# Kernel tuning notes

Hardware: AMD Instinct MI355X
Metric: run time of the kernel (lower is better)

Reference implementation:

```python
"""One inference step of a 1-layer hybrid streaming encoder (Hymba-style parallel head groups: GLA + HGRN2), with a Conformer-style macaron pair of half-step SwiGLU FFNs.

Layer (pre-RMSNorm, plain residual adds):
  x = x + 1/2 * SwiGLU1(RMSNorm(x))
  h = RMSNorm(x); p = h @ w_in (one combined projection, columns partitioned over the GLA and HGRN2 head groups)
  x = x + concat(GLA(p_gla), HGRN2(p_hgrn)) @ w_out
  x = x + 1/2 * SwiGLU2(RMSNorm(x))
then one final RMSNorm.
Both mixers are per-frame causal linear recurrences S_t = diag(a_t) S_{t-1} + k_t^T v_t, o_t = q_t S_t,
evaluated chunkwise (blocks of CHUNK frames for the first-chunk group, one block of DEC_SEQ frames for the later chunk).

Inputs:
  x_prompt   (BATCH, SEQ, D_MODEL)          first SEQ frames of BATCH new streams (no history)
  x_sample   (DEC_BATCH, DEC_SEQ, D_MODEL)  next frames of DEC_BATCH running streams
  state_gla  (DEPTH, DEC_BATCH, GLA_HEADS, GLA_DK, GLA_DV)       carried GLA matrix state
  state_hgrn (DEPTH, DEC_BATCH, HG_HEADS, HG_EXPAND, HG_HEAD_DIM) carried HGRN2 expanded state
  weights (stacked over DEPTH)
Outputs (tuple):
  y_prompt          (BATCH, SEQ, D_MODEL)
  y_sample          (DEC_BATCH, DEC_SEQ, D_MODEL)
  state_gla_prompt  (DEPTH, BATCH, GLA_HEADS, GLA_DK, GLA_DV)
  state_hgrn_prompt (DEPTH, BATCH, HG_HEADS, HG_EXPAND, HG_HEAD_DIM)
  state_gla_sample  (DEPTH, DEC_BATCH, GLA_HEADS, GLA_DK, GLA_DV)
  state_hgrn_sample (DEPTH, DEC_BATCH, HG_HEADS, HG_EXPAND, HG_HEAD_DIM)
"""
import jax, jax.numpy as jnp
from jax import lax

D_MODEL = 1024
BATCH = 4
SEQ = 8192
DEPTH = 1
DEC_BATCH = 8
DEC_SEQ = 32

CHUNK = 64
GLA_HEADS = 4
GLA_DK = 64
GLA_DV = 128
GLA_GATE_RANK = 16
GLA_GATE_NORM = 16.0
HG_HEADS = 4
HG_EXPAND = 128
HG_HEAD_DIM = 128
D_FF = 2816
EPS = 1e-6
D_IN = 2 * GLA_HEADS * GLA_DK + 2 * GLA_HEADS * GLA_DV + GLA_GATE_RANK + 2 * HG_HEADS * HG_EXPAND + 2 * HG_HEADS * HG_HEAD_DIM
D_MIX = GLA_HEADS * GLA_DV + HG_HEADS * HG_HEAD_DIM


def _split_indices():
    sizes = (GLA_HEADS * GLA_DK, GLA_HEADS * GLA_DK, GLA_HEADS * GLA_DV, GLA_HEADS * GLA_DV, GLA_GATE_RANK,
             HG_HEADS * HG_EXPAND, HG_HEADS * HG_EXPAND, HG_HEADS * HG_HEAD_DIM, HG_HEADS * HG_HEAD_DIM)
    idx, acc = [], 0
    for s in sizes[:-1]:
        acc += s
        idx.append(acc)
    return idx


def _rmsnorm(x, g):
    xf = x.astype(jnp.float32)
    y = xf * lax.rsqrt(jnp.mean(xf * xf, axis=-1, keepdims=True) + EPS) * g.astype(jnp.float32)
    return y.astype(x.dtype)


def _swiglu(h, w_gate, w_up, w_down):
    return (jax.nn.silu(h @ w_gate) * (h @ w_up)) @ w_down


def _gated_head_norm(o, g, gate):
    o = o * lax.rsqrt(jnp.mean(o * o, axis=-1, keepdims=True) + EPS) * g.astype(jnp.float32)
    return o * jax.nn.silu(gate.astype(jnp.float32))


def _chunked_gated_recurrence(q, k, v, log_a, s0, L):
    """Per-frame causal S_t = diag(exp(log_a_t)) S_{t-1} + k_t^T v_t, o_t = q_t S_t, in blocks of L frames.
    q,k,log_a: (B,T,H,dk); v: (B,T,H,dv); s0: (B,H,dk,dv). Returns o (B,T,H,dv) f32, S_T (B,H,dk,dv) f32."""
    B, T, H, dk = q.shape
    dv = v.shape[-1]
    N = T // L

    def to_blocks(a):
        return a.astype(jnp.float32).reshape(B, N, L, H, a.shape[-1]).transpose(1, 0, 3, 2, 4)

    causal = jnp.tril(jnp.ones((L, L), dtype=bool))[:, :, None]

    def step(S, blk):
        qc, kc, vc, gc = blk
        b = jnp.cumsum(gc, axis=-2)
        decay = jnp.exp(jnp.where(causal, b[..., :, None, :] - b[..., None, :, :], -jnp.inf))
        scores = jnp.einsum('bhid,bhijd,bhjd->bhij', qc, decay, kc)
        o = jnp.einsum('bhid,bhde->bhie', qc * jnp.exp(b), S) + jnp.einsum('bhij,bhje->bhie', scores, vc)
        b_last = b[..., -1:, :]
        S = S * jnp.exp(b_last[..., 0, :])[..., None] + jnp.einsum('bhjd,bhje->bhde', kc * jnp.exp(b_last - b), vc)
        return S, o

    S, o = lax.scan(step, s0.astype(jnp.float32), (to_blocks(q), to_blocks(k), to_blocks(v), to_blocks(log_a)))
    o = o.transpose(1, 0, 3, 2, 4).reshape(B, T, H, dv)
    return o, S


def _mixer(h, w_in, gla_gate_up, gla_gate_bias, gla_onorm, hg_onorm, lb, s_gla, s_hg, L):
    B, T, _ = h.shape
    proj = h @ w_in
    gq, gk, gv, gr, gd, hq, hf, hi, hgate = jnp.split(proj, _split_indices(), axis=-1)
    gla_log_a = jax.nn.log_sigmoid((gd @ gla_gate_up + gla_gate_bias).astype(jnp.float32)) / GLA_GATE_NORM
    q = gq.reshape(B, T, GLA_HEADS, GLA_DK) * (GLA_DK ** -0.5)
    k = gk.reshape(B, T, GLA_HEADS, GLA_DK)
    v = gv.reshape(B, T, GLA_HEADS, GLA_DV)
    o_gla, s_gla_new = _chunked_gated_recurrence(q, k, v, gla_log_a.reshape(B, T, GLA_HEADS, GLA_DK), s_gla, L)
    o_gla = _gated_head_norm(o_gla, gla_onorm, gr.reshape(B, T, GLA_HEADS, GLA_DV))
    z = hf.astype(jnp.float32).reshape(B, T, HG_HEADS, HG_EXPAND)
    lb = lb.reshape(HG_HEADS, HG_EXPAND)
    f = lb + (1.0 - lb) * jax.nn.sigmoid(z)
    hk = (1.0 - lb) * jax.nn.sigmoid(-z)
    hqs = jax.nn.silu(hq.astype(jnp.float32)).reshape(B, T, HG_HEADS, HG_EXPAND)
    hv = hi.reshape(B, T, HG_HEADS, HG_HEAD_DIM)
    o_hg, s_hg_new = _chunked_gated_recurrence(hqs, hk, hv, jnp.log(f), s_hg, L)
    o_hg = _gated_head_norm(o_hg, hg_onorm, hgate.reshape(B, T, HG_HEADS, HG_HEAD_DIM))
    o = jnp.concatenate([o_gla.reshape(B, T, -1), o_hg.reshape(B, T, -1)], axis=-1)
    return o.astype(h.dtype), s_gla_new, s_hg_new


def _trunk(x, s_gla, s_hg, L, params, lb_all):
    (norm_ffn1, ffn1_w_gate, ffn1_w_up, ffn1_w_down, norm_mix, w_in, gla_gate_up, gla_gate_bias,
     gla_onorm, hg_onorm, w_out, norm_ffn2, ffn2_w_gate, ffn2_w_up, ffn2_w_down, norm_final) = params
    new_gla, new_hg = [], []
    for l in range(DEPTH):
        x = x + 0.5 * _swiglu(_rmsnorm(x, norm_ffn1[l]), ffn1_w_gate[l], ffn1_w_up[l], ffn1_w_down[l])
        mix, sg, sh = _mixer(_rmsnorm(x, norm_mix[l]), w_in[l], gla_gate_up[l], gla_gate_bias[l],
                             gla_onorm[l], hg_onorm[l], lb_all[l], s_gla[l], s_hg[l], L)
        x = x + mix @ w_out[l]
        x = x + 0.5 * _swiglu(_rmsnorm(x, norm_ffn2[l]), ffn2_w_gate[l], ffn2_w_up[l], ffn2_w_down[l])
        new_gla.append(sg)
        new_hg.append(sh)
    return _rmsnorm(x, norm_final), jnp.stack(new_gla), jnp.stack(new_hg)


def setup_inputs(seed: int = 0) -> dict:
    key = jax.random.key(seed)
    ks = jax.random.split(key, 24)
    f32 = jnp.float32
    nrm = lambda k, shape, s: jax.random.normal(k, shape, f32) * s
    gain = lambda k, shape: 1.0 + 0.01 * jax.random.normal(k, shape, f32)
    return {
        "x_prompt": nrm(ks[0], (BATCH, SEQ, D_MODEL), 1.0),
        "x_sample": nrm(ks[1], (DEC_BATCH, DEC_SEQ, D_MODEL), 1.0),
        "state_gla": nrm(ks[2], (DEPTH, DEC_BATCH, GLA_HEADS, GLA_DK, GLA_DV), 1.0),
        "state_hgrn": nrm(ks[3], (DEPTH, DEC_BATCH, HG_HEADS, HG_EXPAND, HG_HEAD_DIM), 1.0),
        "norm_ffn1": gain(ks[4], (DEPTH, D_MODEL)),
        "ffn1_w_gate": nrm(ks[5], (DEPTH, D_MODEL, D_FF), D_MODEL ** -0.5),
        "ffn1_w_up": nrm(ks[6], (DEPTH, D_MODEL, D_FF), D_MODEL ** -0.5),
        "ffn1_w_down": nrm(ks[7], (DEPTH, D_FF, D_MODEL), D_FF ** -0.5),
        "norm_mix": gain(ks[8], (DEPTH, D_MODEL)),
        "w_in": nrm(ks[9], (DEPTH, D_MODEL, D_IN), D_MODEL ** -0.5),
        "gla_gate_up": nrm(ks[10], (DEPTH, GLA_GATE_RANK, GLA_HEADS * GLA_DK), GLA_GATE_RANK ** -0.5),
        "gla_gate_bias": nrm(ks[11], (DEPTH, GLA_HEADS * GLA_DK), 0.01),
        "gla_onorm": gain(ks[12], (DEPTH, GLA_DV)),
        "hg_lower_bound_logits": nrm(ks[13], (DEPTH + 1, HG_HEADS * HG_EXPAND), 0.1),
        "hg_onorm": gain(ks[14], (DEPTH, HG_HEAD_DIM)),
        "w_out": nrm(ks[15], (DEPTH, D_MIX, D_MODEL), D_MIX ** -0.5),
        "norm_ffn2": gain(ks[16], (DEPTH, D_MODEL)),
        "ffn2_w_gate": nrm(ks[17], (DEPTH, D_MODEL, D_FF), D_MODEL ** -0.5),
        "ffn2_w_up": nrm(ks[18], (DEPTH, D_MODEL, D_FF), D_MODEL ** -0.5),
        "ffn2_w_down": nrm(ks[19], (DEPTH, D_FF, D_MODEL), D_FF ** -0.5),
        "norm_final": gain(ks[20], (D_MODEL,)),
    }


def reference(x_prompt, x_sample, state_gla, state_hgrn, norm_ffn1, ffn1_w_gate, ffn1_w_up, ffn1_w_down,
              norm_mix, w_in, gla_gate_up, gla_gate_bias, gla_onorm, hg_lower_bound_logits, hg_onorm, w_out,
              norm_ffn2, ffn2_w_gate, ffn2_w_up, ffn2_w_down, norm_final):
    params = (norm_ffn1, ffn1_w_gate, ffn1_w_up, ffn1_w_down, norm_mix, w_in, gla_gate_up, gla_gate_bias,
              gla_onorm, hg_onorm, w_out, norm_ffn2, ffn2_w_gate, ffn2_w_up, ffn2_w_down, norm_final)
    lb_all = jnp.cumsum(jax.nn.softmax(hg_lower_bound_logits.astype(jnp.float32), axis=0), axis=0)
    Bp = x_prompt.shape[0]
    zero_gla = jnp.zeros((DEPTH, Bp, GLA_HEADS, GLA_DK, GLA_DV), jnp.float32)
    zero_hg = jnp.zeros((DEPTH, Bp, HG_HEADS, HG_EXPAND, HG_HEAD_DIM), jnp.float32)
    L_prompt = min(CHUNK, x_prompt.shape[1])
    y_prompt, gla_p, hg_p = _trunk(x_prompt, zero_gla, zero_hg, L_prompt, params, lb_all)
    y_sample, gla_s, hg_s = _trunk(x_sample, state_gla, state_hgrn, x_sample.shape[1], params, lb_all)
    sd_g, sd_h = state_gla.dtype, state_hgrn.dtype
    return (y_prompt, y_sample, gla_p.astype(sd_g), hg_p.astype(sd_h), gla_s.astype(sd_g), hg_s.astype(sd_h))
```

## Files before the change

kernel.hip:

```cpp
#include <hip/hip_runtime.h>
#include <hip/hip_cooperative_groups.h>
#include <cstdio>
#include <cstdint>
namespace cg = cooperative_groups;
namespace pg8 {
#define PG8_LAS __attribute__((address_space(3)))
typedef unsigned short bf16_t;
typedef short bf16x8 __attribute__((ext_vector_type(8)));
typedef float f32x4 __attribute__((ext_vector_type(4)));
typedef unsigned u32x4 __attribute__((ext_vector_type(4)));
constexpr int BM = 256, BK = 64, HALF = 128, HTB = HALF * BK * 2  , STAGE_BYTES = 8 * HTB, NXCD = 8, WGM = 8;

__host__ __device__ __forceinline__ int lds_byte(int r, int c) { const int st = (r >> 4) * 2 + (c >> 5), rr = r & 15, cc = c & 31, ob = rr * 64 + cc * 2; return st * 1024 + (ob ^ (((ob >> 9) & 1) << 5)); }
__host__ __device__ __forceinline__ void stage_rc(int b, int& R, int& C) { const int st = b / 1024, sb = b % 1024, swz = sb ^ (((sb >> 9) & 1) << 5); R = (st >> 1) * 16 + swz / 64; C = (st & 1) * 32 + (swz % 64) / 2; }
__host__ __device__ __forceinline__ int perm32(int rho) { const int n = rho >> 4, i = rho & 15; return 8 * (i >> 2) + 4 * n + (i & 3); }

struct Unit { int pm, pn; };
struct Gemm { const bf16_t* A; const bf16_t* Bt; int M, N, K; };

struct StaticOrder {
    int nM, nN, nwg, G, c;
    __host__ __device__ void init(int M, int N, int G_, int c_) { nM = M / BM; nN = N / BM; nwg = nM * nN; G = G_; c = c_; }
    __host__ __device__ bool next(int i, Unit& u) const {
        const long L = (long)i * G + c; if (L >= nwg) return false;
// ... 341 lines not shown
        }
#pragma unroll
        for (int m = 0; m < 4; ++m) O[m] = (f32x4){0.f, 0.f, 0.f, 0.f};
#pragma unroll
        for (int s = 0; s < L::NKS; ++s) {
            const f32x4 ea = *(RLAS f32x4*)(lds + L::OFF_E + (32 * s + 4 * g) * 4), eb = *(RLAS f32x4*)(lds + L::OFF_E + (32 * s + 16 + 4 * g) * 4);
            const f32x4 sa = S[2 * s] * ea, sb = S[2 * s + 1] * eb;
            u32x4 sp; sp.x = pkbf(sa[0], sa[1]); sp.y = pkbf(sa[2], sa[3]); sp.z = pkbf(sb[0], sb[1]); sp.w = pkbf(sb[2], sb[3]);
            const bf16x8 sf = __builtin_bit_cast(bf16x8, sp);
#pragma unroll
            for (int m = 0; m < 4; ++m) {
                const s16x4 qlo = *(RLAS s16x4*)(lds + L::OFF_Q + (16 * m + r) * L::PK + (32 * s + 4 * g) * 2), qhi = *(RLAS s16x4*)(lds + L::OFF_Q + (16 * m + r) * L::PK + (32 * s + 16 + 4 * g) * 2);
                const bf16x8 qf = __builtin_shufflevector(qlo, qhi, 0, 1, 2, 3, 4, 5, 6, 7);
                O[m] = __builtin_amdgcn_mfma_f32_16x16x32_bf16(qf, sf, O[m], 0, 0, 0);
            }
        }
        REC_BAR();
    }
    const bf16x8 vf0 = tr_frag(lds + L::OFF_V, L::PV, 0, e0, lane), vf1 = tr_frag(lds + L::OFF_V, L::PV, 32, e0, lane);
    if (DO_OUT) {
#pragma unroll
        for (int m = 0; m < 4; ++m) {
            const bf16x8 p0 = *(RLAS bf16x8*)(lds + L::OFF_P + (16 * m + r) * L::PP + (8 * g) * 2), p1 = *(RLAS bf16x8*)(lds + L::OFF_P + (16 * m + r) * L::PP + (32 + 8 * g) * 2);
            O[m] = __builtin_amdgcn_mfma_f32_16x16x32_bf16(p0, vf0, O[m], 0, 0, 0);
            O[m] = __builtin_amdgcn_mfma_f32_16x16x32_bf16(p1, vf1, O[m], 0, 0, 0);
        }
    }
#pragma unroll
    for (int dt = 0; dt < L::NDT; ++dt) {
        const f32x4 dv = *(RLAS f32x4*)(lds + L::OFF_D + (16 * dt + 4 * g) * 4);
        const bf16x8 k0 = tr_frag(lds + L::OFF_KH, L::PK, 0, 16 * dt, lane), k1 = tr_frag(lds + L::OFF_KH, L::PK, 32, 16 * dt, lane);
        f32x4 acc = S[dt] * dv;
        acc = __builtin_amdgcn_mfma_f32_16x16x32_bf16(k0, vf0, acc, 0, 0, 0);
        acc = __builtin_amdgcn_mfma_f32_16x16x32_bf16(k1, vf1, acc, 0, 0, 0);
        S[dt] = acc;
    }
    if (DO_OUT) {
#pragma unroll
        for (int m = 0; m < 4; ++m)
#pragma unroll
            for (int ii = 0; ii < 4; ++ii) *(RLAS float*)(lds + L::OFF_O + (16 * m + 4 * g + ii) * L::PO + (e0 + r) * 4) = O[m][ii];
        REC_BAR();
        const int orow = tid >> 3, oc = (tid & 7) * 16;
        f32x4 ov[4]; float ss = 0.f;
#pragma unroll
        for (int c = 0; c < 4; ++c) { ov[c] = *(RLAS f32x4*)(lds + L::OFF_O + orow * L::PO + (oc + 4 * c) * 4); ss += (ov[c][0] * ov[c][0] + ov[c][1] * ov[c][1]) + (ov[c][2] * ov[c][2] + ov[c][3] * ov[c][3]); }
        ss += __shfl_xor(ss, 1); ss += __shfl_xor(ss, 2); ss += __shfl_xor(ss, 4);
        const float rs = rsqrtf(ss * (1.0f / 128.0f) + R_EPS);
        if (orow < tvalid) {
            const size_t row = row0 + orow;
            const unsigned gw[8] = {w.g0.x, w.g0.y, w.g0.z, w.g0.w, w.g1.x, w.g1.y, w.g1.z, w.g1.w};
            unsigned ow[8];
#pragma unroll
            for (int c = 0; c < 8; ++c) {
                const float ga = bflo(gw[c]), gb = bfhi(gw[c]);
                const float oa = ov[c >> 1][(c & 1) * 2] * rs * io.onorm[oc + 2 * c] * (ga * __builtin_amdgcn_rcpf(1.f + __expf(-ga)));
                const float ob = ov[c >> 1][(c & 1) * 2 + 1] * rs * io.onorm[oc + 2 * c + 1] * (gb * __builtin_amdgcn_rcpf(1.f + __expf(-gb)));
                ow[c] = pkbf(oa, ob);
            }
            u32x4* op = (u32x4*)(io.MIX + row * DM + io.ooff + oc);
            op[0] = (u32x4){ow[0], ow[1], ow[2], ow[3]}; op[1] = (u32x4){ow[4], ow[5], ow[6], ow[7]};
        }
    } else {
        REC_BAR();
    }
}

template <int NDT> __device__ __forceinline__ void load_state(f32x4 (&S)[NDT], const float* mem) {
    const int tid_ = otid(), lane = tid_ & 63, wave = tid_ >> 6, r = lane & 15, g = lane >> 4;
#pragma unroll
    for (int dt = 0; dt < NDT; ++dt)
#pragma unroll
        for (int i = 0; i < 4; ++i) S[dt][i] = mem ? mem[(16 * dt + 4 * g + i) * 128 + 16 * wave + r] : 0.f;
}
template <int NDT> __device__ __forceinline__ void store_state(const f32x4 (&S)[NDT], float* mem) {
    const int tid_ = otid(), lane = tid_ & 63, wave = tid_ >> 6, r = lane & 15, g = lane >> 4;
#pragma unroll
    for (int dt = 0; dt < NDT; ++dt)
#pragma unroll
        for (int i = 0; i < 4; ++i) mem[(16 * dt + 4 * g + i) * 128 + 16 * wave + r] = S[dt][i];
}

struct RecArgs {
    const bf16* P; const float* GA; bf16* MIX; const float* lbl; const float* gla_onorm; const float* hg_onorm;
    const float* st_gla_in; const float* st_hg_in; float* ST; float* DT; float* out_sgp; float* out_shp; float* out_sgs; float* out_shs;
};
constexpr int SC_TOK = 256, NCH = SC_TOK / 64, NSC = 8192 / SC_TOK, ST_PER = 4 * 64 * 128 + 4 * 128 * 128, DT_PER = 4 * 64 + 4 * 128;

template <int DK, bool HG> __device__ __forceinline__ HeadIo make_io(const RecArgs& a, int h) {
    HeadIo io; io.P = a.P; io.GA = a.GA; io.MIX = a.MIX;
    if (HG) { io.qoff = 1536 + h * 128; io.koff = 2048 + h * 128; io.voff = 2560 + h * 128; io.goff = 3072 + h * 128; io.ooff = 512 + h * 128; io.gaoff = 0; io.onorm = a.hg_onorm;
        const int d = 2 * (otid() % (DK / 2)); const float l0 = a.lbl[h * 128 + d], l1 = a.lbl[512 + h * 128 + d], m0 = a.lbl[h * 128 + d + 1], m1 = a.lbl[512 + h * 128 + d + 1];
        io.lb0 = 1.0f / (1.0f + __expf(l1 - l0)); io.lb1 = 1.0f / (1.0f + __expf(m1 - m0)); }
    else { io.qoff = h * 64; io.koff = 256 + h * 64; io.voff = 512 + h * 128; io.goff = 1024 + h * 128; io.ooff = h * 128; io.gaoff = h * 64; io.onorm = a.gla_onorm; io.lb0 = 0.f; io.lb1 = 0.f; }
    return io;
}

template <int DK, bool HG> __device__ __forceinline__ void r1_unit(RLAS unsigned char* lds, const RecArgs& a, int seq, int sc, int h) {
    const HeadIo io = make_io<DK, HG>(a, h);
    f32x4 S[DK / 16]; load_state<DK / 16>(S, nullptr); float dtot = 1.f;
    const size_t rb = (size_t)seq * 8192 + sc * SC_TOK;
    Raw<DK, HG, false> cur, nxt; load_raw<DK, HG, false>(io, rb, 64, cur);
#pragma unroll 1
    for (int c = 0; c < NCH; ++c) { if (c + 1 < NCH) load_raw<DK, HG, false>(io, rb + (c + 1) * 64, 64, nxt); chunk<DK, HG, false>(lds, io, cur, rb + c * 64, 64, S, dtot); cur = nxt; }
    const size_t u = (size_t)seq * NSC + sc;
    store_state<DK / 16>(S, a.ST + u * ST_PER + (HG ? 32768 + h * 16384 : h * 8192));
    { const int t_ = otid(); if (t_ < DK) a.DT[u * DT_PER + (HG ? 256 + h * 128 : h * 64) + t_] = dtot; }
}
template <int DK, bool HG> __device__ __forceinline__ void r3_unit(RLAS unsigned char* lds, const RecArgs& a, int seq, int sc, int h) {
    const HeadIo io = make_io<DK, HG>(a, h);
    const size_t u = (size_t)seq * NSC + sc;
    f32x4 S[DK / 16]; load_state<DK / 16>(S, a.ST + u * ST_PER + (HG ? 32768 + h * 16384 : h * 8192)); float dtot = 1.f;
    const size_t rb = (size_t)seq * 8192 + sc * SC_TOK;
    Raw<DK, HG, true> cur, nxt; load_raw<DK, HG, true>(io, rb, 64, cur);
#pragma unroll 1
    for (int c = 0; c < NCH; ++c) { if (c + 1 < NCH) load_raw<DK, HG, true>(io, rb + (c + 1) * 64, 64, nxt); chunk<DK, HG, true>(lds, io, cur, rb + c * 64, 64, S, dtot); cur = nxt; }
    if (sc == NSC - 1) store_state<DK / 16>(S, (HG ? a.out_shp : a.out_sgp) + (size_t)(seq * 4 + h) * DK * 128);
}
template <int DK, bool HG> __device__ __forceinline__ void rs_unit(RLAS unsigned char* lds, const RecArgs& a, int seq, int h) {
    const HeadIo io = make_io<DK, HG>(a, h);
    f32x4 S[DK / 16]; load_state<DK / 16>(S, (HG ? a.st_hg_in : a.st_gla_in) + (size_t)(seq * 4 + h) * DK * 128); float dtot = 1.f;
    Raw<DK, HG, true> cur; load_raw<DK, HG, true>(io, (size_t)32768 + seq * 32, 32, cur);
    chunk<DK, HG, true>(lds, io, cur, (size_t)32768 + seq * 32, 32, S, dtot);
    store_state<DK / 16>(S, (HG ? a.out_shs : a.out_sgs) + (size_t)(seq * 4 + h) * DK * 128);
}
__device__ __forceinline__ void decode_unit(int u, int& scidx, int& head) { scidx = u >> 3; head = ((u & 7) + 4 * ((u >> 8) & 1)) & 7; }

__device__ __forceinline__ void phase_r1(RLAS unsigned char* lds, const RecArgs& a, int G, int bx) {
    for (int u = bx; u < 4 * NSC * 8; u += G) { int scidx, head; decode_unit(u, scidx, head); const int seq = scidx / NSC, sc = scidx % NSC;
        if (sc == NSC - 1) continue;
        if (head < 4) r1_unit<64, false>(lds, a, seq, sc, head); else r1_unit<128, true>(lds, a, seq, sc, head - 4); }
}
__device__ __forceinline__ void phase_r2(const RecArgs& a, int gtid, int NGT) {
    for (int idx = gtid; idx < 4 * ST_PER; idx += NGT) {
        const int seq = idx / ST_PER, off = idx % ST_PER; int dti;
        if (off < 32768) dti = (off / 8192) * 64 + (off % 8192) / 128; else { const int o2 = off - 32768; dti = 256 + (o2 / 16384) * 128 + (o2 % 16384) / 128; }
        float x = 0.f;
        for (int s0 = 0; s0 < NSC; s0 += 8) {
            float tmp[8], dd[8];
#pragma unroll
            for (int j = 0; j < 8; ++j) { const size_t u = (size_t)seq * NSC + s0 + j; const bool has = (s0 + j) < NSC - 1; tmp[j] = has ? a.ST[u * ST_PER + off] : 0.f; dd[j] = has ? a.DT[u * DT_PER + dti] : 0.f; }
#pragma unroll
            for (int j = 0; j < 8; ++j) { const size_t u = (size_t)seq * NSC + s0 + j; a.ST[u * ST_PER + off] = x; x = dd[j] * x + tmp[j]; }
        }
    }
}
__device__ __forceinline__ void phase_r3(RLAS unsigned char* lds, const RecArgs& a, int G, int bx) {
    for (int u = bx; u < 4 * NSC * 8; u += G) { int scidx, head; decode_unit(u, scidx, head); const int seq = scidx / NSC, sc = scidx % NSC;
        if (head < 4) r3_unit<64, false>(lds, a, seq, sc, head); else r3_unit<128, true>(lds, a, seq, sc, head - 4); }
    for (int u = bx; u < 64; u += G) { const int seq = u >> 3, head = u & 7;
        if (head < 4) rs_unit<64, false>(lds, a, seq, head); else rs_unit<128, true>(lds, a, seq, head - 4); }
}
}
#define GAS __attribute__((address_space(1)))
#define LAS __attribute__((address_space(3)))
typedef unsigned short bf16;
typedef unsigned v4u __attribute__((ext_vector_type(4)));
typedef float f32x4 __attribute__((ext_vector_type(4)));
constexpr int NWAVES = 8;
constexpr int D = 1024, FF = 2816, MP = 32768, MS = 256, M = MP + MS, PW = 3584, NIN = 3840, DINSRC = 3600;
constexpr float EPS = 1e-6f;
constexpr size_t MiB = 1u << 20;
constexpr size_t WS_SSQ = 0, SSQ_STRIDE = (size_t)M * 4;
constexpr size_t WS_WGU1 = 1 * MiB, WS_WD1 = 12 * MiB, WS_WIN = 18 * MiB, WS_WO = 26 * MiB, WS_WGU2 = 28 * MiB, WS_WD2 = 39 * MiB;
constexpr size_t WS_XB = 45 * MiB, WS_MIX = 110 * MiB, WS_P = 175 * MiB, WS_HID = WS_P, WS_GA = 401 * MiB, WS_ST = 434 * MiB, WS_DT = 483 * MiB, WS_DUMMY = 484 * MiB, WS_END = 512 * MiB;
static_assert(WS_P + (size_t)M * PW * 2 <= WS_GA && WS_GA + (size_t)M * 256 * 4 <= WS_ST && WS_XB + (size_t)M * D * 2 <= WS_MIX && WS_MIX + (size_t)M * D * 2 <= WS_P, "ws map");
constexpr size_t O_Y = 0, O_SGP = (size_t)M * D, O_SHP = O_SGP + 4 * 4 * 64 * 128, O_SGS = O_SHP + 4 * 4 * 128 * 128, O_SHS = O_SGS + 8 * 4 * 64 * 128, O_END = O_SHS + 8 * 4 * 128 * 128;
constexpr int LDS_BYTES = 147456;

__device__ __forceinline__ unsigned f2bf(float f) { unsigned u = __builtin_bit_cast(unsigned, f); return (u + 0x7fffu + ((u >> 16) & 1u)) >> 16; }
__device__ __forceinline__ unsigned pk2(float lo, float hi) { return f2bf(lo) | (f2bf(hi) << 16); }
__device__ __forceinline__ float bf2f(bf16 b) { return __builtin_bit_cast(float, (unsigned)b << 16); }
#define LDS_WAIT() asm volatile("s_waitcnt lgkmcnt(0)" ::: "memory")

#ifndef DUPMASK
#define DUPMASK 0
#endif
struct Args { const float* in[21]; float* out; unsigned char* ws; int ph_lo, ph_hi, dup, pad; };
typedef const Args __attribute__((address_space(4))) CArgs;

__device__ __forceinline__ float wave_sum(float v) {
#pragma unroll
    for (int o = 1; o < 64; o <<= 1) v += __shfl_xor(v, o);
    return v;
}
__device__ __forceinline__ void tr_item(const float* W, int ldw, int src_col0, int k0, const float* gain, bf16* WT, int K, int dst_row0, LAS float* scr, int lane) {
    float w[32];
    const float* wp = W + (size_t)(k0 + (lane >> 5)) * ldw + src_col0 + (lane & 31);
#pragma unroll
    for (int i = 0; i < 32; ++i) w[i] = __builtin_nontemporal_load(wp + (size_t)(2 * i) * ldw);
    if (gain) {
#pragma unroll
        for (int i = 0; i < 32; ++i) w[i] *= gain[k0 + 2 * i + (lane >> 5)];
    }
#pragma unroll
    for (int i = 0; i < 32; ++i) scr[(2 * i + (lane >> 5)) * 33 + (lane & 31)] = w[i];
    LDS_WAIT(); asm volatile("" ::: "memory");
    const int c = lane & 7;
#pragma unroll
    for (int j = 0; j < 4; ++j) { const int n = (lane >> 3) + 8 * j; const LAS float* s = scr + (8 * c) * 33 + n;
        v4u o; o.x = pk2(s[0 * 33], s[1 * 33]); o.y = pk2(s[2 * 33], s[3 * 33]); o.z = pk2(s[4 * 33], s[5 * 33]); o.w = pk2(s[6 * 33], s[7 * 33]);
        *(v4u*)(WT + (size_t)(dst_row0 + n) * K + k0 + 8 * c) = o; }
    LDS_WAIT(); asm volatile("" ::: "memory");
}
__device__ __forceinline__ void weff_item(const float* Win, const float* up, int n0, int k0, const float* gain, bf16* WT, LAS float* scr, int lane) {
    float upr[16];
#pragma unroll
    for (int r = 0; r < 16; ++r) upr[r] = up[r * 256 + n0 + (lane & 31)];
#pragma unroll 4
    for (int i = 0; i < 32; ++i) { const int kk = 2 * i + (lane >> 5); const float* wr = Win + (size_t)(k0 + kk) * DINSRC + 1536; float s = 0.f;
#pragma unroll
        for (int r = 0; r < 16; ++r) s += wr[r] * upr[r];
        scr[kk * 33 + (lane & 31)] = s * gain[k0 + kk]; }
    LDS_WAIT(); asm volatile("" ::: "memory");
    const int c = lane & 7;
#pragma unroll
    for (int j = 0; j < 4; ++j) { const int n = (lane >> 3) + 8 * j; const LAS float* s = scr + (8 * c) * 33 + n;
        v4u o; o.x = pk2(s[0 * 33], s[1 * 33]); o.y = pk2(s[2 * 33], s[3 * 33]); o.z = pk2(s[4 * 33], s[5 * 33]); o.w = pk2(s[6 * 33], s[7 * 33]);
        *(v4u*)(WT + (size_t)(3584 + n0 + n) * 1024 + k0 + 8 * c) = o; }
    LDS_WAIT(); asm volatile("" ::: "memory");
}
__device__ __forceinline__ void gu_item(int r, const float* wg, const float* wu, const float* gain, bf16* WT, LAS float* scr, int lane) {
    const int kb = r / 176, nb = r % 176, dst = 32 * nb, tile = dst >> 8, j = dst & 255;
    const float* W = (j < 128) ? wg : wu; const int src = tile * 128 + (j & 127);
    tr_item(W, FF, src, 64 * kb, gain, WT, D, dst, scr, lane);
}

__device__ __forceinline__ int opaque_tid() { int t = threadIdx.x; asm volatile("" : "+v"(t)); return t; }
__device__ __forceinline__ void p0_prologue(CArgs& a, LAS unsigned char* lds, int G, int bx) {
    const int tid = opaque_tid(), lane = tid & 63, wave = __builtin_amdgcn_readfirstlane(tid >> 6);
    const int gw = bx * NWAVES + wave, NGW = G * NWAVES, gtid = bx * (NWAVES * 64) + tid, NGT = G * NWAVES * 64;
    LAS float* scr = (LAS float*)(lds + wave * 16384);
    unsigned char* ws = a.ws;
    constexpr int I_GU = 16 * 176, I_D = 44 * 32, I_IN = 16 * 112, I_EFF = 16 * 8, I_O = 16 * 32;
    constexpr int NITEMS = 2 * I_GU + 2 * I_D + I_IN + I_EFF + I_O;
    for (int it = gw; it < NITEMS; it += NGW) {
        int r = it; asm volatile("" : "+s"(ws));
        if (r < I_GU) { gu_item(r, a.in[5], a.in[6], a.in[4], (bf16*)(ws + WS_WGU1), scr, lane); continue; } r -= I_GU;
        if (r < I_D) { tr_item(a.in[7], D, 32 * (r % 32), 64 * (r / 32), nullptr, (bf16*)(ws + WS_WD1), FF, 32 * (r % 32), scr, lane); continue; } r -= I_D;
        if (r < I_IN) { const int kb = r / 112, nb = r % 112, dst = 32 * nb, src = dst < 1536 ? dst : dst + 16;
            tr_item(a.in[9], DINSRC, src, 64 * kb, a.in[8], (bf16*)(ws + WS_WIN), D, dst, scr, lane); continue; } r -= I_IN;
        if (r < I_EFF) { weff_item(a.in[9], a.in[10], 32 * (r % 8), 64 * (r / 8), a.in[8], (bf16*)(ws + WS_WIN), scr, lane); continue; } r -= I_EFF;
        if (r < I_O) { tr_item(a.in[15], D, 32 * (r % 32), 64 * (r / 32), nullptr, (bf16*)(ws + WS_WO), D, 32 * (r % 32), scr, lane); continue; } r -= I_O;
        if (r < I_GU) { gu_item(r, a.in[17], a.in[18], a.in[16], (bf16*)(ws + WS_WGU2), scr, lane); continue; } r -= I_GU;
        tr_item(a.in[19], D, 32 * (r % 32), 64 * (r / 32), nullptr, (bf16*)(ws + WS_WD2), FF, 32 * (r % 32), scr, lane);
    }
    float* ssq1 = (float*)(ws + WS_SSQ); bf16* XB = (bf16*)(ws + WS_XB);
    for (int m0 = 2 * gw; m0 < M; m0 += 2 * NGW) {
        f32x4 v[2][4]; float s[2];
#pragma unroll
        for (int h = 0; h < 2; ++h) { const int m = m0 + h;
            const float* xrow = (m < MP) ? a.in[0] + (size_t)m * D : a.in[1] + (size_t)(m - MP) * D;
            const f32x4* xr = (const f32x4*)xrow + lane;
#pragma unroll
            for (int j = 0; j < 4; ++j) v[h][j] = __builtin_nontemporal_load(xr + 64 * j); }
#pragma unroll
        for (int h = 0; h < 2; ++h) { const int m = m0 + h; float ss = 0.f;
#pragma unroll
            for (int j = 0; j < 4; ++j) ss += (v[h][j].x * v[h][j].x + v[h][j].y * v[h][j].y) + (v[h][j].z * v[h][j].z + v[h][j].w * v[h][j].w);
            s[h] = wave_sum(ss);
            unsigned long long* o8 = (unsigned long long*)(XB + (size_t)m * D) + lane;
#pragma unroll
            for (int j = 0; j < 4; ++j) o8[64 * j] = (unsigned long long)pk2(v[h][j].x, v[h][j].y) | ((unsigned long long)pk2(v[h][j].z, v[h][j].w) << 32);
            if (lane == 0) ssq1[m] = s[h]; }
    }
    for (int i = gtid; i < 3 * M; i += NGT) ssq1[M + i] = 0.f;
}

__device__ __forceinline__ void p8_final(CArgs& a, int G, int bx) {
    const int tid = opaque_tid(), lane = tid & 63, wave = __builtin_amdgcn_readfirstlane(tid >> 6);
    const int gw = bx * NWAVES + wave, NGW = G * NWAVES;
    const float* ssq4 = (const float*)(a.ws + WS_SSQ) + 3 * (size_t)M; const bf16* XB = (const bf16*)(a.ws + WS_XB);
    const f32x4* g = (const f32x4*)a.in[20] + 2 * lane;
    f32x4 gv[2][2];
#pragma unroll
    for (int j = 0; j < 2; ++j) { gv[j][0] = g[128 * j]; gv[j][1] = g[128 * j + 1]; }
    for (int m0 = 2 * gw; m0 < M; m0 += 2 * NGW) {
        v4u xv[2][2];
#pragma unroll
        for (int h = 0; h < 2; ++h)
#pragma unroll
            for (int j = 0; j < 2; ++j) xv[h][j] = __builtin_nontemporal_load((const v4u*)(XB + (size_t)(m0 + h) * D) + lane + 64 * j);
#pragma unroll
        for (int h = 0; h < 2; ++h) { const float rs = rsqrtf(ssq4[m0 + h] * (1.0f / 1024.0f) + EPS); f32x4* yr = (f32x4*)(a.out + (size_t)(m0 + h) * D) + 2 * lane;
#pragma unroll
            for (int j = 0; j < 2; ++j) { const v4u x = xv[h][j];
                const f32x4 lo = {__builtin_bit_cast(float, x.x << 16), __builtin_bit_cast(float, x.x & 0xffff0000u), __builtin_bit_cast(float, x.y << 16), __builtin_bit_cast(float, x.y & 0xffff0000u)};
                const f32x4 hi = {__builtin_bit_cast(float, x.z << 16), __builtin_bit_cast(float, x.z & 0xffff0000u), __builtin_bit_cast(float, x.w << 16), __builtin_bit_cast(float, x.w & 0xffff0000u)};
                __builtin_nontemporal_store(lo * rs * gv[j][0], yr + 128 * j); __builtin_nontemporal_store(hi * rs * gv[j][1], yr + 128 * j + 1); } }
    }
}

__device__ __forceinline__ CArgs& kargs() { CArgs* p = (CArgs*)__builtin_amdgcn_kernarg_segment_ptr(); asm volatile("" : "+s"(p)); return *p; }
__global__ void __launch_bounds__(NWAVES * 64, 2) mega_fwd(Args args_unused) {
    extern __shared__ __attribute__((aligned(16))) unsigned char lds_raw[];
    cg::grid_group grid = cg::this_grid();
    LAS unsigned char* lds = (LAS unsigned char*)lds_raw;
    const int G = gridDim.x, bx = blockIdx.x;
    const int lo = kargs().ph_lo, hi = kargs().ph_hi, dup = kargs().dup;
#define IN(k) (lo <= (k) && (k) < hi)
#define BOTH(k) (IN(k) && IN((k) + 1))
#define GRID_BAR() grid.sync()
#define REP(k) for (int rep_ = ((dup >> (k)) & 1); rep_ >= 0; --rep_)
#define SSQ(a, i) ((float*)((a).ws + WS_SSQ) + (size_t)(i) * M)

    if (IN(0)) REP(0) { p0_prologue(kargs(), lds, G, bx); if (BOTH(0)) GRID_BAR(); }
    if (IN(1)) REP(1) {
        CArgs& a = kargs(); unsigned char* ws = a.ws;
        pg8::Gemm g{(const bf16*)(ws + WS_XB), (const bf16*)(ws + WS_WGU1), M, 2 * FF, D}; pg8::StaticOrder S; S.init(M, 2 * FF, G, bx);
        pg8::EpiUp E{(bf16*)(ws + WS_HID), FF, SSQ(a, 0)};
        pg8::gemm_phase<pg8::EpiUp, pg8::StaticOrder, true, true>(lds, g, S, E);
        if (BOTH(1)) GRID_BAR();
    }
    if (IN(2)) REP(2) {
        CArgs& a = kargs(); unsigned char* ws = a.ws;
        pg8::Gemm g{(const bf16*)(ws + WS_HID), (const bf16*)(ws + WS_WD1), M, D, FF}; pg8::StaticOrder S; S.init(M, D, G, bx);
        pg8::EpiRes E{a.in[0], a.in[1], MP / 256, (bf16*)(ws + WS_XB), rep_ ? (float*)(ws + WS_DUMMY) : SSQ(a, 1), rep_ ? 0.f : 0.5f};
        pg8::gemm_phase<pg8::EpiRes, pg8::StaticOrder, true, true>(lds, g, S, E);
        if (BOTH(2)) GRID_BAR();
    }
    if (IN(3)) REP(3) {
        CArgs& a = kargs(); unsigned char* ws = a.ws;
        pg8::Gemm g{(const bf16*)(ws + WS_XB), (const bf16*)(ws + WS_WIN), M, NIN, D}; pg8::StaticOrder S; S.init(M, NIN, G, bx);
        pg8::EpiWin E{(bf16*)(ws + WS_P), (float*)(ws + WS_GA), SSQ(a, 1), a.in[11]};
        pg8::gemm_phase<pg8::EpiWin, pg8::StaticOrder, true, true>(lds, g, S, E);
        if (BOTH(3)) GRID_BAR();
    }
#define MAKE_RA(a) rec::RecArgs ra{(const bf16*)((a).ws + WS_P), (const float*)((a).ws + WS_GA), (bf16*)((a).ws + WS_MIX), (a).in[13], (a).in[12], (a).in[14], (a).in[2], (a).in[3], \
                        (float*)((a).ws + WS_ST), (float*)((a).ws + WS_DT), (a).out + O_SGP, (a).out + O_SHP, (a).out + O_SGS, (a).out + O_SHS}
    if (IN(4)) REP(4) { CArgs& a = kargs(); MAKE_RA(a); rec::phase_r1(lds, ra, G, bx); if (BOTH(4)) GRID_BAR(); }
    if (IN(5)) { CArgs& a = kargs(); MAKE_RA(a); rec::phase_r2(ra, bx * (NWAVES * 64) + opaque_tid(), G * NWAVES * 64); if (BOTH(5)) GRID_BAR(); }
    if (IN(6)) REP(6) { CArgs& a = kargs(); MAKE_RA(a); rec::phase_r3(lds, ra, G, bx); if (BOTH(6)) GRID_BAR(); }
    if (IN(7)) REP(7) {
        CArgs& a = kargs(); unsigned char* ws = a.ws;
        pg8::Gemm g{(const bf16*)(ws + WS_MIX), (const bf16*)(ws + WS_WO), M, D, D}; pg8::StaticOrder S; S.init(M, D, G, bx);
        pg8::EpiRes E{nullptr, nullptr, 1 << 30, (bf16*)(ws + WS_XB), rep_ ? (float*)(ws + WS_DUMMY) : SSQ(a, 2), rep_ ? 0.f : 1.0f};
        pg8::gemm_phase<pg8::EpiRes, pg8::StaticOrder, true, true>(lds, g, S, E);
        if (BOTH(7)) GRID_BAR();
    }
    if (IN(8)) REP(8) {
        CArgs& a = kargs(); unsigned char* ws = a.ws;
        pg8::Gemm g{(const bf16*)(ws + WS_XB), (const bf16*)(ws + WS_WGU2), M, 2 * FF, D}; pg8::StaticOrder S; S.init(M, 2 * FF, G, bx);
        pg8::EpiUp E{(bf16*)(ws + WS_HID), FF, SSQ(a, 2)};
        pg8::gemm_phase<pg8::EpiUp, pg8::StaticOrder, true, true>(lds, g, S, E);
        if (BOTH(8)) GRID_BAR();
    }
    if (IN(9)) REP(9) {
        CArgs& a = kargs(); unsigned char* ws = a.ws;
        pg8::Gemm g{(const bf16*)(ws + WS_HID), (const bf16*)(ws + WS_WD2), M, D, FF}; pg8::StaticOrder S; S.init(M, D, G, bx);
        pg8::EpiRes E{nullptr, nullptr, 1 << 30, (bf16*)(ws + WS_XB), rep_ ? (float*)(ws + WS_DUMMY) : SSQ(a, 3), rep_ ? 0.f : 0.5f};
        pg8::gemm_phase<pg8::EpiRes, pg8::StaticOrder, true, true>(lds, g, S, E);
        if (BOTH(9)) GRID_BAR();
    }
    if (IN(10)) p8_final(kargs(), G, bx);
#undef IN
#undef BOTH
}

extern "C" void kernel_launch(void* const* d_in, const int* in_sizes, int n_in, void* d_out, int out_size, void* d_ws, size_t ws_size, hipStream_t stream) {
    static int grid = 0;
    if (grid == 0) {
        if (n_in != 21 || out_size != (int)O_END || ws_size < WS_END) { fprintf(stderr, "kernel_launch: unexpected sizes n_in %d out %d ws %zu\n", n_in, out_size, ws_size); grid = -1; return; }
        int dev = 0, cus = 0, per_cu = 0;
        (void)hipGetDevice(&dev); (void)hipDeviceGetAttribute(&cus, hipDeviceAttributeMultiprocessorCount, dev);
        if (hipFuncSetAttribute((const void*)mega_fwd, hipFuncAttributeMaxDynamicSharedMemorySize, LDS_BYTES) != hipSuccess) { fprintf(stderr, "hipFuncSetAttribute failed\n"); grid = -1; return; }
        if (hipOccupancyMaxActiveBlocksPerMultiprocessor(&per_cu, (const void*)mega_fwd, NWAVES * 64, LDS_BYTES) != hipSuccess || per_cu < 1) { fprintf(stderr, "occupancy query: %d\n", per_cu); per_cu = 1; }
        (void)hipGetLastError();
        grid = cus * per_cu;
    }
    if (grid < 0) return;
    Args a{};
    for (int i = 0; i < 21; ++i) a.in[i] = (const float*)d_in[i];
    a.out = (float*)d_out; a.ws = (unsigned char*)d_ws;
    a.ph_lo = 0; a.ph_hi = 11; a.dup = DUPMASK;
    void* kargs[] = {&a};
    hipError_t e = hipLaunchCooperativeKernel((const void*)mega_fwd, dim3(grid), dim3(NWAVES * 64), kargs, LDS_BYTES, stream);
    if (e != hipSuccess) fprintf(stderr, "cooperative launch failed: %s (grid %d)\n", hipGetErrorString(e), grid);
}
```

Before: 2.006 ms.

## Split decode-token rows out of big GEMMs into narrow skinny-GEMM units

Each GEMM phase previously covered M = prompt + sample rows, which adds an extra 256-row tile band for the 256 sample tokens. The big tiled GEMM now handles only the prompt rows. The sample rows are computed by a new skinny-M MFMA routine that splits N into narrow 16/32-column slices spread across blocks, each with its own epilogue (SwiGLU, residual+ssq, w_in activations). The aim is to make the decode tail finish faster, at the cost of duplicated epilogue logic and a separate per-wave LDS staging path.

```diff
diff --git a/kernel.hip b/kernel.hip
--- a/kernel.hip
+++ b/kernel.hip
@@ -517,6 +517,109 @@
         if (head < 4) rs_unit<64, false>(lds, a, seq, head); else rs_unit<128, true>(lds, a, seq, head - 4); }
 }
 }
+namespace sg {
+typedef unsigned short bf16;
+typedef short bf16x8 __attribute__((ext_vector_type(8)));
+typedef float f32x4 __attribute__((ext_vector_type(4)));
+typedef unsigned u32x2 __attribute__((ext_vector_type(2)));
+typedef unsigned u32x4 __attribute__((ext_vector_type(4)));
+__device__ __forceinline__ int otid() { int t = threadIdx.x; asm volatile("" : "+v"(t)); return t; }
+__device__ __forceinline__ unsigned pkbf(float lo, float hi) { return rec::pkbf(lo, hi); }
+__device__ __forceinline__ float silu_f(float g) { return g * __builtin_amdgcn_rcpf(1.0f + __expf(-g)); }
+
+constexpr int SPITCH = 272, WREG = 64 * SPITCH;
+template <int NT, class Epi>
+__device__ __forceinline__ void unit(__attribute__((address_space(3))) unsigned char* lds, const bf16* A, int K, const bf16* bt0, const bf16* bt1, const Epi& E) {
+    typedef __attribute__((address_space(3))) unsigned char* lptr;
+    const int tid = otid(), lane = tid & 63, wave = tid >> 6, r = lane & 15, g = lane >> 4;
+    constexpr int NL = 8 + 4 * NT;
+    const lptr img = lds + wave * WREG;
+    const bf16* gp[NL];
+#pragma unroll
+    for (int j = 0; j < NL; ++j) { const int row = 4 * j + g;
+        const bf16* base = (j < 8) ? A + (size_t)(32 * wave + row) * K : (j < 12 ? bt0 + (size_t)(row - 32) * K : bt1 + (size_t)(row - 48) * K);
+        gp[j] = base + 8 * r; }
+    const lptr wp = img + g * SPITCH + 16 * r;
+    f32x4 acc[2][NT];
+#pragma unroll
+    for (int mt = 0; mt < 2; ++mt)
+#pragma unroll
+        for (int nt = 0; nt < NT; ++nt) acc[mt][nt] = (f32x4){0.f, 0.f, 0.f, 0.f};
+    u32x4 st[NL];
+    const int nb = K / 128;
+#pragma unroll
+    for (int j = 0; j < NL; ++j) st[j] = *(const u32x4*)(gp[j]);
+#pragma unroll 1
+    for (int b = 0; b < nb; ++b) {
+#pragma unroll
+        for (int j = 0; j < NL; ++j) *(__attribute__((address_space(3))) u32x4*)(wp + 4 * j * SPITCH) = st[j];
+        if (b + 1 < nb) {
+#pragma unroll
+            for (int j = 0; j < NL; ++j) st[j] = *(const u32x4*)(gp[j] + (size_t)(b + 1) * 128);
+        }
+        asm volatile("s_waitcnt lgkmcnt(0)" ::: "memory");
+#pragma unroll
+        for (int u = 0; u < 4; ++u) {
+            bf16x8 af[2], bfr[NT];
+#pragma unroll
+            for (int mt = 0; mt < 2; ++mt) af[mt] = *(const __attribute__((address_space(3))) bf16x8*)(img + (16 * mt + r) * SPITCH + (4 * u + g) * 16);
+#pragma unroll
+            for (int nt = 0; nt < NT; ++nt) bfr[nt] = *(const __attribute__((address_space(3))) bf16x8*)(img + (32 + 16 * nt + r) * SPITCH + (4 * u + g) * 16);
+#pragma unroll
+            for (int mt = 0; mt < 2; ++mt)
+#pragma unroll
+                for (int nt = 0; nt < NT; ++nt) acc[mt][nt] = __builtin_amdgcn_mfma_f32_16x16x32_bf16(bfr[nt], af[mt], acc[mt][nt], 0, 0, 0);
+        }
+        asm volatile("s_waitcnt lgkmcnt(0)" ::: "memory");
+    }
+    E(acc, wave, r, g);
+}
+
+struct EpiUpS {
+    bf16* H; int ldh; const float* ssq; int hc0;
+    __device__ __forceinline__ void operator()(const f32x4 (&acc)[2][2], int wave, int r, int g) const {
+#pragma unroll
+        for (int mt = 0; mt < 2; ++mt) { const int row = 32 * wave + 16 * mt + r; const float rs = rsqrtf(ssq[row] * (1.0f / 1024.0f) + 1e-6f);
+            float h[4];
+#pragma unroll
+            for (int i = 0; i < 4; ++i) h[i] = silu_f(acc[mt][0][i] * rs) * (acc[mt][1][i] * rs);
+            *(u32x2*)(H + (size_t)row * ldh + hc0 + 4 * g) = (u32x2){pkbf(h[0], h[1]), pkbf(h[2], h[3])}; }
+    }
+};
+struct EpiResS {
+    const float* xf; bf16* xb; float* ssq; float scale; int c0;
+    __device__ __forceinline__ void operator()(const f32x4 (&acc)[2][1], int wave, int r, int g) const {
+#pragma unroll
+        for (int mt = 0; mt < 2; ++mt) { const int row = 32 * wave + 16 * mt + r; const size_t off = (size_t)row * 1024 + c0 + 4 * g; f32x4 res;
+            if (xf) res = *(const f32x4*)(xf + off);
+            else { const u32x2 rb = *(const u32x2*)(xb + off); res = (f32x4){__builtin_bit_cast(float, rb.x << 16), __builtin_bit_cast(float, rb.x & 0xffff0000u), __builtin_bit_cast(float, rb.y << 16), __builtin_bit_cast(float, rb.y & 0xffff0000u)}; }
+            const f32x4 v = res + acc[mt][0] * scale;
+            float s = (v[0] * v[0] + v[1] * v[1]) + (v[2] * v[2] + v[3] * v[3]);
+            s += __shfl_xor(s, 16); s += __shfl_xor(s, 32);
+            if (g == 0) __hip_atomic_fetch_add(ssq + row, s, __ATOMIC_RELAXED, __HIP_MEMORY_SCOPE_AGENT);
+            *(u32x2*)(xb + off) = (u32x2){pkbf(v[0], v[1]), pkbf(v[2], v[3])}; }
+    }
+};
+struct EpiWinS {
+    bf16* P; float* GA; const float* ssq; const float* gbias; int c0;
+    __device__ __forceinline__ void operator()(const f32x4 (&acc)[2][2], int wave, int r, int g) const {
+        const int pn = c0 >> 8;
+#pragma unroll
+        for (int mt = 0; mt < 2; ++mt) { const int row = 32 * wave + 16 * mt + r; const float rs = rsqrtf(ssq[row] * (1.0f / 1024.0f) + 1e-6f);
+#pragma unroll
+            for (int nt = 0; nt < 2; ++nt) { const int col = c0 + 16 * nt + 4 * g; f32x4 v = acc[mt][nt] * rs;
+                if (pn == 14) { const int tc = col & 255; f32x4 o;
+#pragma unroll
+                    for (int i = 0; i < 4; ++i) { const float x = v[i] + gbias[tc + i]; const float ls = fminf(x, 0.f) - __logf(1.0f + __expf(-fabsf(x))); o[i] = __expf(ls * 0.0625f); }
+                    *(f32x4*)(GA + (size_t)row * 256 + tc) = o;
+                } else {
+                    if (pn == 0) v = v * 0.125f;
+                    else if (pn == 6 || pn == 7) { v[0] = silu_f(v[0]); v[1] = silu_f(v[1]); v[2] = silu_f(v[2]); v[3] = silu_f(v[3]); }
+                    *(u32x2*)(P + (size_t)row * 3584 + col) = (u32x2){pkbf(v[0], v[1]), pkbf(v[2], v[3])};
+                } } }
+    }
+};
+}
 #define GAS __attribute__((address_space(1)))
 #define LAS __attribute__((address_space(3)))
 typedef unsigned short bf16;
@@ -672,23 +775,29 @@
     if (IN(0)) REP(0) { p0_prologue(kargs(), lds, G, bx); if (BOTH(0)) GRID_BAR(); }
     if (IN(1)) REP(1) {
         CArgs& a = kargs(); unsigned char* ws = a.ws;
-        pg8::Gemm g{(const bf16*)(ws + WS_XB), (const bf16*)(ws + WS_WGU1), M, 2 * FF, D}; pg8::StaticOrder S; S.init(M, 2 * FF, G, bx);
+        pg8::Gemm g{(const bf16*)(ws + WS_XB), (const bf16*)(ws + WS_WGU1), MP, 2 * FF, D}; pg8::StaticOrder S; S.init(MP, 2 * FF, G, bx);
         pg8::EpiUp E{(bf16*)(ws + WS_HID), FF, SSQ(a, 0)};
         pg8::gemm_phase<pg8::EpiUp, pg8::StaticOrder, true, true>(lds, g, S, E);
+        for (int u = bx; u < FF / 16; u += G) { const int hc0 = 16 * u; const bf16* W = (const bf16*)(ws + WS_WGU1) + (size_t)((hc0 >> 7) * 256 + (hc0 & 127)) * D;
+            sg::EpiUpS Es{(bf16*)(ws + WS_HID) + (size_t)MP * FF, FF, SSQ(a, 0) + MP, hc0}; sg::unit<2>(lds, (const bf16*)(ws + WS_XB) + (size_t)MP * D, D, W, W + (size_t)128 * D, Es); }
         if (BOTH(1)) GRID_BAR();
     }
     if (IN(2)) REP(2) {
         CArgs& a = kargs(); unsigned char* ws = a.ws;
-        pg8::Gemm g{(const bf16*)(ws + WS_HID), (const bf16*)(ws + WS_WD1), M, D, FF}; pg8::StaticOrder S; S.init(M, D, G, bx);
+        pg8::Gemm g{(const bf16*)(ws + WS_HID), (const bf16*)(ws + WS_WD1), MP, D, FF}; pg8::StaticOrder S; S.init(MP, D, G, bx);
         pg8::EpiRes E{a.in[0], a.in[1], MP / 256, (bf16*)(ws + WS_XB), rep_ ? (float*)(ws + WS_DUMMY) : SSQ(a, 1), rep_ ? 0.f : 0.5f};
         pg8::gemm_phase<pg8::EpiRes, pg8::StaticOrder, true, true>(lds, g, S, E);
+        for (int u = bx; u < D / 16; u += G) { const int c0 = 16 * u; const bf16* W = (const bf16*)(ws + WS_WD1) + (size_t)c0 * FF;
+            sg::EpiResS Es{a.in[1], (bf16*)(ws + WS_XB) + (size_t)MP * D, (rep_ ? (float*)(ws + WS_DUMMY) : SSQ(a, 1)) + MP, rep_ ? 0.f : 0.5f, c0}; sg::unit<1>(lds, (const bf16*)(ws + WS_HID) + (size_t)MP * FF, FF, W, W, Es); }
         if (BOTH(2)) GRID_BAR();
     }
     if (IN(3)) REP(3) {
         CArgs& a = kargs(); unsigned char* ws = a.ws;
-        pg8::Gemm g{(const bf16*)(ws + WS_XB), (const bf16*)(ws + WS_WIN), M, NIN, D}; pg8::StaticOrder S; S.init(M, NIN, G, bx);
+        pg8::Gemm g{(const bf16*)(ws + WS_XB), (const bf16*)(ws + WS_WIN), MP, NIN, D}; pg8::StaticOrder S; S.init(MP, NIN, G, bx);
         pg8::EpiWin E{(bf16*)(ws + WS_P), (float*)(ws + WS_GA), SSQ(a, 1), a.in[11]};
         pg8::gemm_phase<pg8::EpiWin, pg8::StaticOrder, true, true>(lds, g, S, E);
+        for (int u = (bx + G / 2) % G; u < NIN / 32; u += G) { const int c0 = 32 * u; const bf16* W = (const bf16*)(ws + WS_WIN) + (size_t)c0 * D;
+            sg::EpiWinS Es{(bf16*)(ws + WS_P) + (size_t)MP * PW, (float*)(ws + WS_GA) + (size_t)MP * 256, SSQ(a, 1) + MP, a.in[11], c0}; sg::unit<2>(lds, (const bf16*)(ws + WS_XB) + (size_t)MP * D, D, W, W + (size_t)16 * D, Es); }
         if (BOTH(3)) GRID_BAR();
     }
 #define MAKE_RA(a) rec::RecArgs ra{(const bf16*)((a).ws + WS_P), (const float*)((a).ws + WS_GA), (bf16*)((a).ws + WS_MIX), (a).in[13], (a).in[12], (a).in[14], (a).in[2], (a).in[3], \
@@ -698,23 +807,29 @@
     if (IN(6)) REP(6) { CArgs& a = kargs(); MAKE_RA(a); rec::phase_r3(lds, ra, G, bx); if (BOTH(6)) GRID_BAR(); }
     if (IN(7)) REP(7) {
         CArgs& a = kargs(); unsigned char* ws = a.ws;
-        pg8::Gemm g{(const bf16*)(ws + WS_MIX), (const bf16*)(ws + WS_WO), M, D, D}; pg8::StaticOrder S; S.init(M, D, G, bx);
+        pg8::Gemm g{(const bf16*)(ws + WS_MIX), (const bf16*)(ws + WS_WO), MP, D, D}; pg8::StaticOrder S; S.init(MP, D, G, bx);
         pg8::EpiRes E{nullptr, nullptr, 1 << 30, (bf16*)(ws + WS_XB), rep_ ? (float*)(ws + WS_DUMMY) : SSQ(a, 2), rep_ ? 0.f : 1.0f};
         pg8::gemm_phase<pg8::EpiRes, pg8::StaticOrder, true, true>(lds, g, S, E);
+        for (int u = bx; u < D / 16; u += G) { const int c0 = 16 * u; const bf16* W = (const bf16*)(ws + WS_WO) + (size_t)c0 * D;
+            sg::EpiResS Es{nullptr, (bf16*)(ws + WS_XB) + (size_t)MP * D, (rep_ ? (float*)(ws + WS_DUMMY) : SSQ(a, 2)) + MP, rep_ ? 0.f : 1.0f, c0}; sg::unit<1>(lds, (const bf16*)(ws + WS_MIX) + (size_t)MP * D, D, W, W, Es); }
         if (BOTH(7)) GRID_BAR();
     }
     if (IN(8)) REP(8) {
         CArgs& a = kargs(); unsigned char* ws = a.ws;
-        pg8::Gemm g{(const bf16*)(ws + WS_XB), (const bf16*)(ws + WS_WGU2), M, 2 * FF, D}; pg8::StaticOrder S; S.init(M, 2 * FF, G, bx);
+        pg8::Gemm g{(const bf16*)(ws + WS_XB), (const bf16*)(ws + WS_WGU2), MP, 2 * FF, D}; pg8::StaticOrder S; S.init(MP, 2 * FF, G, bx);
         pg8::EpiUp E{(bf16*)(ws + WS_HID), FF, SSQ(a, 2)};
         pg8::gemm_phase<pg8::EpiUp, pg8::StaticOrder, true, true>(lds, g, S, E);
+        for (int u = bx; u < FF / 16; u += G) { const int hc0 = 16 * u; const bf16* W = (const bf16*)(ws + WS_WGU2) + (size_t)((hc0 >> 7) * 256 + (hc0 & 127)) * D;
+            sg::EpiUpS Es{(bf16*)(ws + WS_HID) + (size_t)MP * FF, FF, SSQ(a, 2) + MP, hc0}; sg::unit<2>(lds, (const bf16*)(ws + WS_XB) + (size_t)MP * D, D, W, W + (size_t)128 * D, Es); }
         if (BOTH(8)) GRID_BAR();
     }
     if (IN(9)) REP(9) {
         CArgs& a = kargs(); unsigned char* ws = a.ws;
-        pg8::Gemm g{(const bf16*)(ws + WS_HID), (const bf16*)(ws + WS_WD2), M, D, FF}; pg8::StaticOrder S; S.init(M, D, G, bx);
+        pg8::Gemm g{(const bf16*)(ws + WS_HID), (const bf16*)(ws + WS_WD2), MP, D, FF}; pg8::StaticOrder S; S.init(MP, D, G, bx);
         pg8::EpiRes E{nullptr, nullptr, 1 << 30, (bf16*)(ws + WS_XB), rep_ ? (float*)(ws + WS_DUMMY) : SSQ(a, 3), rep_ ? 0.f : 0.5f};
         pg8::gemm_phase<pg8::EpiRes, pg8::StaticOrder, true, true>(lds, g, S, E);
+        for (int u = bx; u < D / 16; u += G) { const int c0 = 16 * u; const bf16* W = (const bf16*)(ws + WS_WD2) + (size_t)c0 * FF;
+            sg::EpiResS Es{nullptr, (bf16*)(ws + WS_XB) + (size_t)MP * D, (rep_ ? (float*)(ws + WS_DUMMY) : SSQ(a, 3)) + MP, rep_ ? 0.f : 0.5f, c0}; sg::unit<1>(lds, (const bf16*)(ws + WS_HID) + (size_t)MP * FF, FF, W, W, Es); }
         if (BOTH(9)) GRID_BAR();
     }
     if (IN(10)) p8_final(kargs(), G, bx);
```

Result: faster. 1.926 ms (-4.0%).
